# Kernel optimization log

Measured on AMD Instinct MI355X. Metric: run time of the kernel, lower is better.

Reference implementation:

```python
import math
import jax, jax.numpy as jnp
from jax import lax
import numpy as np

D_MODEL = 1024
BATCH = 4
SEQ = 4096
DEPTH = 2
DEC_BATCH = 16
DEC_SEQ = 16
PAST_LEN = 4096

CHUNK = 64
N_A = DEPTH // 2
N_B = DEPTH - N_A
N_MEM = 256
DA_HEADS = 4
DA_QK = 64
DA_V = 2 * DA_QK
DA_W = DA_HEADS * DA_V
SW_HEADS = 8
SW_KV = 2
SW_GROUP = SW_HEADS // SW_KV
SW_HD = 64
SW_W = SW_HEADS * SW_HD
WINDOW = 128
MEM_HEADS = 4
MEM_HD = 128
MEM_W = MEM_HEADS * MEM_HD
MIX_W = DA_W + MEM_W
A_SIZES = (DA_HEADS * 2 * DA_QK, DA_HEADS * 2 * DA_QK, DA_W, DA_W, MEM_W, MEM_W)
B_SIZES = (SW_W, SW_W, MEM_W, MEM_W)
ROPE_THETA = 500000.0
ROT_FRAC = 4
Q_BLOCK = 128
DN_ALPHA = (2 * DEPTH) ** 0.25
DN_BETA = (8 * DEPTH) ** -0.25
LN_EPS = 1e-5
NEG = -1e30


def _split(h, sizes):
    return jnp.split(h, [int(c) for c in np.cumsum(sizes)[:-1]], axis=-1)


def rope_tables(pos):
    half = SW_HD // ROT_FRAC // 2
    inv = ROPE_THETA ** (-jnp.arange(half, dtype=jnp.float32) / half)
    ang = pos.astype(jnp.float32)[:, None] * inv[None, :]
    return jnp.cos(ang), jnp.sin(ang)


def apply_partial_rope(x, cos, sin):
    r = x.shape[-1] // ROT_FRAC
    half = r // 2
    shape = (1, cos.shape[0]) + (1,) * (x.ndim - 3) + (half,)
    c = cos.reshape(shape).astype(x.dtype)
    s = sin.reshape(shape).astype(x.dtype)
    x1, x2, xp = x[..., :half], x[..., half:r], x[..., r:]
    return jnp.concatenate([x1 * c - x2 * s, x2 * c + x1 * s, xp], axis=-1)


def layer_norm(x, g, b):
    xf = x.astype(jnp.float32)
    mu = jnp.mean(xf, -1, keepdims=True)
    var = jnp.mean(jnp.square(xf - mu), -1, keepdims=True)
    return ((xf - mu) * lax.rsqrt(var + LN_EPS) * g.astype(jnp.float32) + b.astype(jnp.float32)).astype(x.dtype)


def head_rms(o, g):
    of = o.astype(jnp.float32)
    return (of * lax.rsqrt(jnp.mean(of * of, -1, keepdims=True) + LN_EPS) * g.astype(jnp.float32)).astype(o.dtype)


def mem_kv(mem, w):
    B = mem.shape[0]
    k, v = jnp.split(mem @ w, 2, axis=-1)
    return k.reshape(B, N_MEM, MEM_HEADS, MEM_HD), v.reshape(B, N_MEM, MEM_HEADS, MEM_HD)


def mem_attend(q, mk, mv):
    s = jnp.einsum('bqhd,bkhd->bhqk', q, mk).astype(jnp.float32) * (MEM_HD ** -0.5)
    p = jax.nn.softmax(s, axis=-1)
    o = jnp.einsum('bhqk,bkhd->bqhd', p.astype(mv.dtype), mv)
    return o.reshape(q.shape[0], q.shape[1], MEM_W)


def diff_attend(q, k, v, mask, lam):
    s = jnp.einsum('bqhcd,bkhcd->bhcqk', q, k).astype(jnp.float32) * (DA_QK ** -0.5)
    if mask is not None:
        s = jnp.where(mask, s, NEG)
    p = jax.nn.softmax(s, axis=-1)
    a = p[:, :, 0] - lam * p[:, :, 1]
    return jnp.einsum('bhqk,bkhd->bqhd', a.astype(v.dtype), v)


def diff_prompt(q, k, v, lam):
    B, S = q.shape[:2]
    nb = S // Q_BLOCK
    qb = q.reshape((B, nb, Q_BLOCK) + q.shape[2:]).swapaxes(0, 1)
    kchunk = jnp.arange(S) // CHUNK

    def one(args):
        qi, i = args
        qchunk = (i * Q_BLOCK + jnp.arange(Q_BLOCK)) // CHUNK
        return diff_attend(qi, k, v, kchunk[None, :] <= qchunk[:, None], lam)

    out = lax.map(one, (qb, jnp.arange(nb)))
    return out.swapaxes(0, 1).reshape(B, S, DA_HEADS, DA_V)


def sink_softmax(s, sinks):
    sk = sinks.astype(jnp.float32).reshape(SW_KV, SW_GROUP)[:, :, None, None]
    sk = jnp.broadcast_to(sk, s.shape[:-1] + (1,))
    return jax.nn.softmax(jnp.concatenate([s, sk], axis=-1), axis=-1)[..., :-1]


def swa_prompt(q, k, v, sinks):
    B, S = q.shape[:2]
    nc = S // CHUNK
    nw = WINDOW // CHUNK
    qc = q.reshape(B, nc, CHUNK, SW_KV, SW_GROUP, SW_HD)
    pad = ((0, 0), (WINDOW, 0), (0, 0), (0, 0))
    kc = jnp.pad(k, pad).reshape(B, nc + nw, CHUNK, SW_KV, SW_HD)
    vc = jnp.pad(v, pad).reshape(B, nc + nw, CHUNK, SW_KV, SW_HD)
    kb = jnp.concatenate([kc[:, j:j + nc] for j in range(nw + 1)], axis=2)
    vb = jnp.concatenate([vc[:, j:j + nc] for j in range(nw + 1)], axis=2)
    s = jnp.einsum('bcqkgd,bcskd->bckgqs', qc, kb).astype(jnp.float32) * (SW_HD ** -0.5)
    blk = jnp.repeat(jnp.arange(nw + 1), CHUNK)[None, :]
    valid = (jnp.arange(nc)[:, None] + blk) >= nw
    s = jnp.where(valid[None, :, None, None, None, :], s, NEG)
    p = sink_softmax(s, sinks)
    o = jnp.einsum('bckgqs,bcskd->bcqkgd', p.astype(v.dtype), vb)
    return o.reshape(B, S, SW_W)


def swa_sample(q, k, v, sinks):
    B, T = q.shape[:2]
    s = jnp.einsum('bqkgd,bskd->bkgqs', q, k).astype(jnp.float32) * (SW_HD ** -0.5)
    p = sink_softmax(s, sinks)
    o = jnp.einsum('bkgqs,bskd->bqkgd', p.astype(v.dtype), v)
    return o.reshape(B, T, SW_W)


def a_project(x, w_in, cos, sin):
    B, T, _ = x.shape
    q, k, v, gd, mq, gm = _split(x @ w_in, A_SIZES)
    q = apply_partial_rope(q.reshape(B, T, DA_HEADS, 2, DA_QK), cos, sin)
    k = apply_partial_rope(k.reshape(B, T, DA_HEADS, 2, DA_QK), cos, sin)
    return q, k, v.reshape(B, T, DA_HEADS, DA_V), gd, mq.reshape(B, T, MEM_HEADS, MEM_HD), gm


def b_project(x, w_in, cos, sin):
    B, T, _ = x.shape
    q, gs, mq, gm = _split(x @ w_in, B_SIZES)
    q = apply_partial_rope(q.reshape(B, T, SW_KV, SW_GROUP, SW_HD), cos, sin)
    return q, gs, mq.reshape(B, T, MEM_HEADS, MEM_HD), gm


def shared_kv(h, w_kv, cos, sin):
    B, T, _ = h.shape
    k, v = jnp.split(h @ w_kv, 2, axis=-1)
    k = apply_partial_rope(k.reshape(B, T, SW_KV, SW_HD), cos, sin)
    return k, v.reshape(B, T, SW_KV, SW_HD)


def diff_finish(od, g, lam_init):
    B, T = od.shape[:2]
    return (head_rms(od, g) * (1.0 - lam_init)).reshape(B, T, DA_W)


def merge(x, o1, g1, o2, g2, w_out, ln_g, ln_b):
    mix = jnp.concatenate([o1 * jax.nn.silu(g1), o2 * jax.nn.silu(g2)], axis=-1)
    return layer_norm(DN_ALPHA * x + mix @ w_out, ln_g, ln_b)


def setup_inputs(seed: int = 0) -> dict:
    key = jax.random.key(seed)
    ks = jax.random.split(key, 24)

    def nrm(k, shape, scale=1.0):
        return jax.random.normal(k, shape, jnp.float32) * scale

    wr = min(WINDOW, PAST_LEN)
    return {
        "x_prompt": nrm(ks[0], (BATCH, SEQ, D_MODEL)),
        "x_sample": nrm(ks[1], (DEC_BATCH, DEC_SEQ, D_MODEL)),
        "mem_prompt": nrm(ks[2], (BATCH, N_MEM, D_MODEL)),
        "cache_diff_k": nrm(ks[3], (N_A, DEC_BATCH, PAST_LEN, DA_HEADS, 2, DA_QK)),
        "cache_diff_v": nrm(ks[4], (N_A, DEC_BATCH, PAST_LEN, DA_HEADS, DA_V)),
        "cache_swa_k": nrm(ks[5], (DEC_BATCH, wr, SW_KV, SW_HD)),
        "cache_swa_v": nrm(ks[6], (DEC_BATCH, wr, SW_KV, SW_HD)),
        "cache_mem_k": nrm(ks[7], (DEPTH, DEC_BATCH, N_MEM, MEM_HEADS, MEM_HD)),
        "cache_mem_v": nrm(ks[8], (DEPTH, DEC_BATCH, N_MEM, MEM_HEADS, MEM_HD)),
        "w_in_a": nrm(ks[9], (N_A, D_MODEL, sum(A_SIZES)), D_MODEL ** -0.5),
        "lam_q1": nrm(ks[10], (N_A, DA_QK), 0.1),
        "lam_k1": nrm(ks[11], (N_A, DA_QK), 0.1),
        "lam_q2": nrm(ks[12], (N_A, DA_QK), 0.1),
        "lam_k2": nrm(ks[13], (N_A, DA_QK), 0.1),
        "diff_norm_g": 1.0 + nrm(ks[14], (N_A, DA_V), 0.02),
        "w_in_b": nrm(ks[15], (N_B, D_MODEL, sum(B_SIZES)), D_MODEL ** -0.5),
        "sinks": nrm(ks[16], (N_B, SW_HEADS), 0.5),
        "w_kv_shared": nrm(ks[17], (D_MODEL, 2 * SW_KV * SW_HD), D_MODEL ** -0.5),
        "w_mem_kv": nrm(ks[18], (DEPTH, D_MODEL, 2 * MEM_W), D_MODEL ** -0.5),
        "w_out": nrm(ks[19], (DEPTH, MIX_W, D_MODEL), MIX_W ** -0.5 * DN_BETA),
        "ln_g": 1.0 + nrm(ks[20], (DEPTH, D_MODEL), 0.02),
        "ln_b": nrm(ks[21], (DEPTH, D_MODEL), 0.02),
    }


def reference(x_prompt, x_sample, mem_prompt, cache_diff_k, cache_diff_v, cache_swa_k, cache_swa_v,
              cache_mem_k, cache_mem_v, w_in_a, lam_q1, lam_k1, lam_q2, lam_k2, diff_norm_g,
              w_in_b, sinks, w_kv_shared, w_mem_kv, w_out, ln_g, ln_b):
    S = x_prompt.shape[1]
    T = x_sample.shape[1]
    P = cache_diff_k.shape[2]
    cos_p, sin_p = rope_tables(jnp.arange(S))
    cos_s, sin_s = rope_tables(P + jnp.arange(T))
    xp, xs = x_prompt, x_sample
    dkp, dvp, dks, dvs, mkp, mvp = [], [], [], [], [], []
    for l in range(DEPTH):
        mk_p, mv_p = mem_kv(mem_prompt, w_mem_kv[l])
        mkp.append(mk_p)
        mvp.append(mv_p)
        mk_s, mv_s = cache_mem_k[l], cache_mem_v[l]
        if l < N_A:
            lam_init = 0.8 - 0.6 * math.exp(-0.3 * l)
            lam = (jnp.exp(jnp.sum(lam_q1[l].astype(jnp.float32) * lam_k1[l].astype(jnp.float32)))
                   - jnp.exp(jnp.sum(lam_q2[l].astype(jnp.float32) * lam_k2[l].astype(jnp.float32)))
                   + lam_init)
            q, k, v, gd, mq, gm = a_project(xp, w_in_a[l], cos_p, sin_p)
            od = diff_finish(diff_prompt(q, k, v, lam), diff_norm_g[l], lam_init)
            om = mem_attend(mq, mk_p, mv_p)
            xp = merge(xp, od, gd, om, gm, w_out[l], ln_g[l], ln_b[l])
            dkp.append(k)
            dvp.append(v)
            q, k, v, gd, mq, gm = a_project(xs, w_in_a[l], cos_s, sin_s)
            kk = jnp.concatenate([cache_diff_k[l].astype(k.dtype), k], axis=1)
            vv = jnp.concatenate([cache_diff_v[l].astype(v.dtype), v], axis=1)
            od = diff_finish(diff_attend(q, kk, vv, None, lam), diff_norm_g[l], lam_init)
            om = mem_attend(mq, mk_s, mv_s)
            xs = merge(xs, od, gd, om, gm, w_out[l], ln_g[l], ln_b[l])
            dks.append(k)
# ... rest of the reference not shown
```

## Files before the change

### kernel.hip

```cpp
#include <hip/hip_runtime.h>
#include <hip/hip_cooperative_groups.h>
#include <cstdio>
#include <cstdint>
namespace cg = cooperative_groups;
namespace pg8 {
#define PG8_LAS __attribute__((address_space(3)))
typedef unsigned short bf16_t;
typedef short bf16x8 __attribute__((ext_vector_type(8)));
typedef float f32x4 __attribute__((ext_vector_type(4)));
typedef unsigned u32x4 __attribute__((ext_vector_type(4)));
constexpr int BM = 256, BK = 64, HALF = 128, HTB = HALF * BK * 2  , STAGE_BYTES = 8 * HTB, NXCD = 8, WGM = 8;

__host__ __device__ __forceinline__ int lds_byte(int r, int c) { const int st = (r >> 4) * 2 + (c >> 5), rr = r & 15, cc = c & 31, ob = rr * 64 + cc * 2; return st * 1024 + (ob ^ (((ob >> 9) & 1) << 5)); }
__host__ __device__ __forceinline__ void stage_rc(int b, int& R, int& C) { const int st = b / 1024, sb = b % 1024, swz = sb ^ (((sb >> 9) & 1) << 5); R = (st >> 1) * 16 + swz / 64; C = (st & 1) * 32 + (swz % 64) / 2; }
__host__ __device__ __forceinline__ int perm32(int rho) { const int n = rho >> 4, i = rho & 15; return 8 * (i >> 2) + 4 * n + (i & 3); }

struct Unit { int pm, pn; };
struct Gemm { const bf16_t* A; const bf16_t* Bt; int M, N, K; };

struct StaticOrder {
    int nM, nN, nwg, G, c;
    __host__ __device__ void init(int M, int N, int G_, int c_) { nM = M / BM; nN = N / BM; nwg = nM * nN; G = G_; c = c_; }
    __host__ __device__ bool next(int i, Unit& u) const {
        const long L = (long)i * G + c; if (L >= nwg) return false;
// ... 163 lines not shown
    static constexpr bool PERM = false, AFTER_DRAIN = false;
    F f;
    __device__ __forceinline__ void operator()(const f32x4 (&acc)[2][2][4][2], const pg8::Unit& u, int wr, int wc, int fr, int fq) const {
#pragma unroll
        for (int ai = 0; ai < 2; ++ai)
#pragma unroll
            for (int m = 0; m < 4; ++m) { const int row = u.pm * 256 + ai * 128 + wr * 64 + m * 16 + fr;
#pragma unroll
                for (int bj = 0; bj < 2; ++bj)
#pragma unroll
                    for (int n = 0; n < 2; ++n) f(row, u.pn * 256 + bj * 128 + wc * 32 + n * 16 + 4 * fq, acc[ai][bj][m][n]); }
    }
};
__device__ __forceinline__ f32x4 rope4(f32x4 v, int col, int pos, const float* rope) {
    f32x4 p; p.x = __shfl_xor(v.x, 32); p.y = __shfl_xor(v.y, 32); p.z = __shfl_xor(v.z, 32); p.w = __shfl_xor(v.w, 32);
    const float* t = rope + ((size_t)pos * 8 + (col & 4)) * 2;
    const f32x4 t0 = *(const f32x4*)t, t1 = *(const f32x4*)(t + 4);
    const float sg = (col & 8) ? 1.f : -1.f;
    f32x4 o; o.x = v.x * t0.x + sg * p.x * t0.y; o.y = v.y * t0.z + sg * p.y * t0.w; o.z = v.z * t1.x + sg * p.z * t1.y; o.w = v.w * t1.z + sg * p.w * t1.w;
    return o;
}
__device__ __forceinline__ void st_bf4(bf16_t* p, f32x4 v) { u32x2 w; w.x = cvtpk(v.x, v.y); w.y = cvtpk(v.z, v.w); *(u32x2*)p = w; }

struct EpiAF {
    bf16_t* PA; float* dout; bf16_t* KS; bf16_t* VS; const float* rope;
    __device__ __forceinline__ void operator()(int row, int col, f32x4 v) const {
        const bool samp = row >= NP; const int rs = row - NP;
        const int pos = samp ? 4096 + (rs & 15) : (row & 4095);
        const int region = col >> 9;
        if (region < 2 && ((col >> 4) & 3) == 0) v = rope4(v, col, pos, rope);
        st_bf4(PA + (size_t)row * NA + col, v);
        if (region == 1 || region == 2) {
            const int c = col & 511;
            if (!samp) *(f32x4*)(dout + (region == 1 ? OFF_DKP : OFF_DVP) + (size_t)row * 512 + c) = v;
            else { *(f32x4*)(dout + (region == 1 ? OFF_DKS : OFF_DVS) + (size_t)rs * 512 + c) = v;
                   st_bf4((region == 1 ? KS : VS) + ((size_t)(rs >> 4) * KSROWS + 4096 + (rs & 15)) * 512 + c, v); }
        }
    }
};
struct EpiMemF {
    bf16_t* MKV; float* dout;
    __device__ __forceinline__ void operator()(int row, int col, f32x4 v) const {
        st_bf4(MKV + (size_t)row * 2048 + col, v);
        const int l = col >> 10, c = col & 1023;
        *(f32x4*)(dout + (c < 512 ? OFF_MKP : OFF_MVP) + (size_t)l * 524288 + (size_t)row * 512 + (c & 511)) = v;
    }
};
struct EpiMergeF {
    const float* base_p; const float* base_s; float* out;
    __device__ __forceinline__ void operator()(int row, int col, f32x4 v) const {
        const float* bp = row < NP ? base_p + (size_t)row * DM + col : base_s + (size_t)(row - NP) * DM + col;
        const f32x4 x = *(const f32x4*)bp;
        *(f32x4*)(out + (size_t)row * DM + col) = x * DN_ALPHA + v;
    }
};
struct EpiBF {
    bf16_t* PB; float* dout; bf16_t* KSW; bf16_t* VSW; const float* rope;
    __device__ __forceinline__ void operator()(int row, int col, f32x4 v) const {
        const bool samp = row >= NP; const int rs = row - NP;
        const int t = samp ? (rs & 15) : (row & 4095);
        const int pos = samp ? 4096 + t : t;
        const bool isk = col >= 2048 && col < 2176;
        if ((col < 512 || isk) && ((col >> 4) & 3) == 0) v = rope4(v, col, pos, rope);
        st_bf4(PB + (size_t)row * NB + col, v);
        if (col >= 2048) {
            const int cc = col & 127;
            if (!samp) { if (t >= 3968) *(f32x4*)(dout + (isk ? OFF_SKP : OFF_SVP) + ((size_t)(row >> 12) * 128 + (t - 3968)) * 128 + cc) = v; }
            else { const int b = rs >> 4;
                   *(f32x4*)(dout + (isk ? OFF_SKS : OFF_SVS) + ((size_t)b * 128 + 112 + t) * 128 + cc) = v;
                   st_bf4((isk ? KSW : VSW) + ((size_t)b * SWROWS + 128 + t) * 128 + cc, v); }
        }
    }
};

namespace att {
constexpr int SHM_V = 16384, SHM_K = 16384;
#define KSWZ(row, colB) ((row) * 256 + ((colB) ^ (((row) & 7) << 4)))
#define SBAR() __builtin_amdgcn_sched_barrier(0)
__device__ __forceinline__ int v_st(int k, int c) { const int kk = (k & ~0xC) | ((k & 4) << 1) | ((k & 8) >> 1); return ((kk >> 3) * 4 + (c >> 5)) * 512 + ((kk & 7) * 32 + (c & 31)) * 2; }
__device__ __forceinline__ int v_rd_base(int lane) { return ((lane & 3) << 3) | (((lane >> 2) & 3) << 6) | (((lane >> 4) & 1) << 5) | (((lane >> 5) & 1) << 8); }
constexpr int v_rd_off(int d0, int ks, int half) { return d0 * 512 + ks * 4096 + half * 2048; }
template <int OFF> __device__ __forceinline__ s16x4 tr_read(int vb) {
    s16x4 r; asm volatile("ds_read_b64_tr_b16 %0, %1 offset:%2" : "=&v"(r) : "v"(vb), "i"(OFF) : "memory"); return r;
}
template <int D0> __device__ __forceinline__ void pv_one(f32x16& od, int vb, bf16x8 pa0, bf16x8 pa1, bf16x8 pa2, bf16x8 pa3) {
    const s16x4 l0 = tr_read<v_rd_off(D0, 0, 0)>(vb), h0 = tr_read<v_rd_off(D0, 0, 1)>(vb), l1 = tr_read<v_rd_off(D0, 1, 0)>(vb), h1 = tr_read<v_rd_off(D0, 1, 1)>(vb);
    const s16x4 l2 = tr_read<v_rd_off(D0, 2, 0)>(vb), h2 = tr_read<v_rd_off(D0, 2, 1)>(vb), l3 = tr_read<v_rd_off(D0, 3, 0)>(vb), h3 = tr_read<v_rd_off(D0, 3, 1)>(vb);
    asm volatile("s_waitcnt lgkmcnt(0)" ::: "memory"); SBAR();
#define PK(L, H) (bf16x8){L[0], L[1], L[2], L[3], H[0], H[1], H[2], H[3]}
    od = __builtin_amdgcn_mfma_f32_32x32x16_bf16(PK(l0, h0), pa0, od, 0, 0, 0);
    od = __builtin_amdgcn_mfma_f32_32x32x16_bf16(PK(l1, h1), pa1, od, 0, 0, 0);
    od = __builtin_amdgcn_mfma_f32_32x32x16_bf16(PK(l2, h2), pa2, od, 0, 0, 0);
    od = __builtin_amdgcn_mfma_f32_32x32x16_bf16(PK(l3, h3), pa3, od, 0, 0, 0);
#undef PK
}
__device__ __forceinline__ void partialSM(f32x16& p0, f32x16& p1, float& m_reg, float& alpha, float C, float thr) {
    float pmax = p0[0];
#pragma unroll
    for (int r = 1; r < 16; ++r) pmax = fmaxf(pmax, p0[r]);
#pragma unroll
    for (int r = 0; r < 16; ++r) pmax = fmaxf(pmax, p1[r]);
    { auto rr = __builtin_amdgcn_permlane32_swap(__float_as_uint(pmax), __float_as_uint(pmax), false, false);
      pmax = fmaxf(__uint_as_float(rr[0]), __uint_as_float(rr[1])); }
    float mn;
    if (__all(pmax - m_reg <= thr)) { mn = m_reg; alpha = 1.f; }
    else { mn = fmaxf(m_reg, pmax); alpha = __builtin_amdgcn_exp2f((m_reg - mn) * C); m_reg = mn; }
    const float mnC = -mn * C;
#pragma unroll
    for (int r = 0; r < 16; ++r) p0[r] = __builtin_amdgcn_exp2f(fmaf(p0[r], C, mnC));
#pragma unroll
    for (int r = 0; r < 16; ++r) p1[r] = __builtin_amdgcn_exp2f(fmaf(p1[r], C, mnC));
}
__device__ __forceinline__ void finishSM(f32x16& p0, f32x16& p1, float alpha, float& l_reg, bf16x8& pa0, bf16x8& pa1, bf16x8& pa2, bf16x8& pa3) {
    float ps = 0;
#pragma unroll
    for (int r = 0; r < 16; ++r) ps += p0[r];
#pragma unroll
    for (int r = 0; r < 16; ++r) ps += p1[r];
    { auto rr = __builtin_amdgcn_permlane32_swap(__float_as_uint(ps), __float_as_uint(ps), false, false);
      ps = __uint_as_float(rr[0]) + __uint_as_float(rr[1]); }
    l_reg = l_reg * alpha + ps;
#define PK4(P, BASE, OUT) do { unsigned a0 = cvtpk(P[BASE + 0], P[BASE + 1]), a1 = cvtpk(P[BASE + 2], P[BASE + 3]);   \
    unsigned b0 = cvtpk(P[BASE + 4], P[BASE + 5]), b1 = cvtpk(P[BASE + 6], P[BASE + 7]);                              \
    auto r0 = __builtin_amdgcn_permlane32_swap(a0, b0, false, false); auto r1 = __builtin_amdgcn_permlane32_swap(a1, b1, false, false); \
    u32x4 w = {r0[0], r1[0], r0[1], r1[1]}; OUT = *reinterpret_cast<bf16x8*>(&w); } while (0)
    PK4(p0, 0, pa0); PK4(p0, 8, pa1); PK4(p1, 0, pa2); PK4(p1, 8, pa3);
#undef PK4
}
template <int QS, bool PVHALF>
__device__ __forceinline__ void attn_core(LAS unsigned char* lds, const bf16_t* Kb, long ldk, const bf16_t* Vb, long ldv, int NT, int nkeys,
                                          const bf16_t* qptr, int wNT, int kcoffB, int pvsel, float C, float thr, f32x16 (&o)[4], float& m_reg, float& l_reg) {
    const int tid = threadIdx.x, lane = tid & 63, r32 = lane & 31, hi = lane >> 5;
    LAS unsigned char* V_lds = lds; LAS unsigned char* K_lds = lds + 2 * SHM_V;
    bf16x8 qr[QS];
#pragma unroll
    for (int d0 = 0; d0 < QS; ++d0) qr[d0] = *(const bf16x8*)(qptr + d0 * 16);
#pragma unroll
    for (int d = 0; d < 4; ++d) o[d] = f32x16{};
    m_reg = -1e30f; l_reg = 0.f;
    const int sr = tid >> 4, sc = (tid & 15) * 8;
    const int vst0 = v_st(sr, sc), vst1 = v_st(32 + sr, sc), kst0 = KSWZ(sr, sc * 2), kst1 = KSWZ(32 + sr, sc * 2);
    const int vb0 = (int)(uintptr_t)V_lds + v_rd_base(lane);
    const bf16_t* kg = Kb + (long)sr * ldk + sc; const bf16_t* vg = Vb + (long)sr * ldv + sc;
    bf16x8 sk0, sk1, sv0, sv1;
#define SLOAD(t) do { const bf16_t* kp_ = kg + (long)(t) * 64 * ldk; const bf16_t* vp_ = vg + (long)(t) * 64 * ldv; \
    sk0 = *(const bf16x8*)kp_; sk1 = *(const bf16x8*)(kp_ + 32 * ldk); sv0 = *(const bf16x8*)vp_; sv1 = *(const bf16x8*)(vp_ + 32 * ldv); } while (0)
#define SWRITE(bf) do { *(LAS bf16x8*)(V_lds + (bf) * SHM_V + vst0) = sv0; *(LAS bf16x8*)(V_lds + (bf) * SHM_V + vst1) = sv1; \
    *(LAS bf16x8*)(K_lds + (bf) * SHM_K + kst0) = sk0; *(LAS bf16x8*)(K_lds + (bf) * SHM_K + kst1) = sk1; } while (0)
    SLOAD(0); SWRITE(0); __syncthreads();
    for (int j = 0; j < NT; ++j) {
        const int cur = j & 1;
        if (j + 1 < NT) SLOAD(j + 1);
        if (j < wNT) {
            f32x16 p0 = f32x16{}, p1 = f32x16{};
            const LAS unsigned char* Ks = K_lds + cur * SHM_K;
#pragma unroll
            for (int d0 = 0; d0 < QS; ++d0) { const int cb = kcoffB + (d0 * 16 + hi * 8) * 2;
                const bf16x8 b0 = *(const LAS bf16x8*)(Ks + KSWZ(r32, cb));
                const bf16x8 b1 = *(const LAS bf16x8*)(Ks + KSWZ(32 + r32, cb));
                p0 = __builtin_amdgcn_mfma_f32_32x32x16_bf16(b0, qr[d0], p0, 0, 0, 0);
                p1 = __builtin_amdgcn_mfma_f32_32x32x16_bf16(b1, qr[d0], p1, 0, 0, 0); }
            if ((j + 1) * 64 > nkeys) { const int kb = j * 64 + 4 * hi;
#pragma unroll
                for (int r = 0; r < 16; ++r) { const int kv = kb + (r & 3) + 8 * (r >> 2); if (kv >= nkeys) p0[r] = -1e30f; if (kv + 32 >= nkeys) p1[r] = -1e30f; } }
            float alpha; bf16x8 pa0, pa1, pa2, pa3;
            partialSM(p0, p1, m_reg, alpha, C, thr);
            finishSM(p0, p1, alpha, l_reg, pa0, pa1, pa2, pa3);
            if (__any(alpha < 1.f)) {
#pragma unroll
                for (int d = 0; d < (PVHALF ? 2 : 4); ++d)
#pragma unroll
                    for (int r = 0; r < 16; ++r) o[d][r] *= alpha; }
            const int vb = vb0 + cur * SHM_V;
            if constexpr (!PVHALF) { pv_one<0>(o[0], vb, pa0, pa1, pa2, pa3); pv_one<1>(o[1], vb, pa0, pa1, pa2, pa3); pv_one<2>(o[2], vb, pa0, pa1, pa2, pa3); pv_one<3>(o[3], vb, pa0, pa1, pa2, pa3); }
            else { if (pvsel == 0) { pv_one<0>(o[0], vb, pa0, pa1, pa2, pa3); pv_one<1>(o[1], vb, pa0, pa1, pa2, pa3); }
                   else { pv_one<2>(o[0], vb, pa0, pa1, pa2, pa3); pv_one<3>(o[1], vb, pa0, pa1, pa2, pa3); } }
        }
        if (j + 1 < NT) SWRITE(cur ^ 1);
        __syncthreads();
    }
#undef SLOAD
#undef SWRITE
}

struct Ctx { LAS unsigned char* lds; int lane, wid, r32, hi; };

template <int ND> __device__ __forceinline__ void store_gated(const f32x16 (&o)[4], float scale, const bf16_t* gate, bf16_t* out, int hi) {
#pragma unroll
    for (int d = 0; d < ND; ++d)
#pragma unroll
        for (int g = 0; g < 4; ++g) { const int dv = 32 * d + 8 * g + 4 * hi;
            const u32x2 gt = *(const u32x2*)(gate + dv);
            f32x4 v; v.x = o[d][4 * g] * scale * silu(bflo(gt.x)); v.y = o[d][4 * g + 1] * scale * silu(bfhi(gt.x));
            v.z = o[d][4 * g + 2] * scale * silu(bflo(gt.y)); v.w = o[d][4 * g + 3] * scale * silu(bfhi(gt.y));
            st_bf4(out + dv, v); }
}

__device__ __forceinline__ void diff_unit(const Ctx& cx, bool samp, int b, int h, int qb, const bf16_t* PA, const bf16_t* KS, const bf16_t* VS, bf16_t* MIX, const float* gnorm, float lam) {
    const int c = cx.wid >> 2, rb = cx.wid & 3;
    long row; bool valid; int NT, wNT, nkeys; const bf16_t* Kb; const bf16_t* Vb; long ldk;
    if (!samp) { row = (long)b * 4096 + qb * 128 + rb * 32 + cx.r32; valid = true; NT = 2 * qb + 2; wNT = 2 * qb + 1 + (rb >> 1); nkeys = NT * 64;
                 Kb = PA + (size_t)b * 4096 * NA + 512 + h * 128; Vb = Kb + 512; ldk = NA; }
    else { row = NP + b * 16 + (cx.r32 < 15 ? cx.r32 : 15); valid = (rb == 0) && cx.r32 < 16; NT = 65; wNT = (rb == 0) ? 65 : 0; nkeys = 4112;
           Kb = KS + (size_t)b * KSROWS * 512 + h * 128; Vb = VS + (size_t)b * KSROWS * 512 + h * 128; ldk = 512; }
    const bf16_t* qptr = PA + (size_t)row * NA + h * 128 + c * 64 + cx.hi * 8;
    f32x16 o[4]; float m, l;
    attn_core<4, false>(cx.lds, Kb, ldk, Vb, ldk, NT, nkeys, qptr, wNT, c * 128, 0, C64, THR64, o, m, l);
    const float inv = l > 0.f ? 1.f / l : 0.f;
    LAS float* xch = (LAS float*)cx.lds + rb * 4096;
    if (c == 1) {
#pragma unroll
        for (int d = 0; d < 4; ++d)
#pragma unroll
            for (int r = 0; r < 16; ++r) xch[(d * 16 + r) * 64 + cx.lane] = o[d][r] * inv; }
    __syncthreads();
    if (c == 0) {
        float ss = 0.f;
#pragma unroll
        for (int d = 0; d < 4; ++d)
#pragma unroll
            for (int r = 0; r < 16; ++r) { const float od = o[d][r] * inv - lam * xch[(d * 16 + r) * 64 + cx.lane]; o[d][r] = od; ss += od * od; }
        ss += __shfl_xor(ss, 32);
        const float rms = rsqrtf(ss * (1.f / 128.f) + 1e-5f) * 0.8f;
        if (valid) {
            const bf16_t* gate = PA + (size_t)row * NA + 1536 + h * 128; bf16_t* out = MIX + (size_t)row * DM + h * 128;
#pragma unroll
            for (int d = 0; d < 4; ++d)
#pragma unroll
                for (int g = 0; g < 4; ++g) { const int dv = 32 * d + 8 * g + 4 * cx.hi;
                    const f32x4 gn = *(const f32x4*)(gnorm + dv); const u32x2 gt = *(const u32x2*)(gate + dv);
                    f32x4 v; v.x = o[d][4 * g] * rms * gn.x * silu(bflo(gt.x)); v.y = o[d][4 * g + 1] * rms * gn.y * silu(bfhi(gt.x));
                    v.z = o[d][4 * g + 2] * rms * gn.z * silu(bflo(gt.y)); v.w = o[d][4 * g + 3] * rms * gn.w * silu(bfhi(gt.y));
                    st_bf4(out + dv, v); }
        }
    }
    __syncthreads();
}
__device__ __forceinline__ void mem_unit(const Ctx& cx, bool samp, int b, int h, int qb, const bf16_t* P, int ldp, int qcol, int gcol,
                                         const bf16_t* Kb, const bf16_t* Vb, long ldk, bf16_t* MIX) {
    long row; bool valid; int wNT;
    if (!samp) { row = (long)b * 4096 + qb * 256 + cx.wid * 32 + cx.r32; valid = true; wNT = 4; }
    else { row = NP + b * 16 + (cx.r32 < 15 ? cx.r32 : 15); valid = (cx.wid == 0) && cx.r32 < 16; wNT = (cx.wid == 0) ? 4 : 0; }
    const bf16_t* qptr = P + (size_t)row * ldp + qcol + h * 128 + cx.hi * 8;
    f32x16 o[4]; float m, l;
    attn_core<8, false>(cx.lds, Kb, ldk, Vb, ldk, 4, 256, qptr, wNT, 0, 0, C128, THR128, o, m, l);
    const float inv = l > 0.f ? 1.f / l : 0.f;
    if (valid) store_gated<4>(o, inv, P + (size_t)row * ldp + gcol + h * 128, MIX + (size_t)row * DM + 512 + h * 128, cx.hi);
}
__device__ __forceinline__ void swa_unit(const Ctx& cx, bool samp, int b, int c, int half, const bf16_t* PB, const bf16_t* KSW, const bf16_t* VSW, bf16_t* MIX, const float* sinks) {
    const int head = cx.wid, kv = cx.wid >> 2;
    long row; bool valid; int NT, nkeys; const bf16_t* Kb; const bf16_t* Vb; long ldk;
    if (!samp) { row = (long)b * 4096 + c * 64 + half * 32 + cx.r32; valid = true; const int c0 = c > 2 ? c - 2 : 0; NT = c - c0 + 1; nkeys = NT * 64;
                 Kb = PB + ((size_t)b * 4096 + c0 * 64) * NB + 2048; Vb = Kb + 128; ldk = NB; }
    else { row = NP + b * 16 + (cx.r32 < 15 ? cx.r32 : 15); valid = cx.r32 < 16; NT = 3; nkeys = 144;
           Kb = KSW + (size_t)b * SWROWS * 128; Vb = VSW + (size_t)b * SWROWS * 128; ldk = 128; }
    const bf16_t* qptr = PB + (size_t)row * NB + head * 64 + cx.hi * 8;
    f32x16 o[4]; float m, l;
    attn_core<4, true>(cx.lds, Kb, ldk, Vb, ldk, NT, nkeys, qptr, NT, kv * 128, kv, C64, THR64, o, m, l);
    const float lt = l + __builtin_amdgcn_exp2f(sinks[head] * LOG2E - m * C64);
    const float inv = 1.f / lt;
    if (valid) store_gated<2>(o, inv, PB + (size_t)row * NB + 512 + head * 64, MIX + (size_t)row * DM + head * 64, cx.hi);
}
#undef KSWZ
#undef SBAR
}

__device__ __forceinline__ float wave_sum(float v) {
#pragma unroll
    for (int o = 1; o < 64; o <<= 1) v += __shfl_xor(v, o);
    return v;
}
__device__ __forceinline__ void p0_transpose_item(const float* W, int K, int N, bf16_t* WT, int row_off, LAS float* scr, int item, int lane) {
    const int nblk = N / 32, kb = item / nblk, nb = item % nblk, k0 = 64 * kb, n0 = 32 * nb;
#pragma unroll 8
    for (int i = 0; i < 32; ++i) { const int kk = 2 * i + (lane >> 5); scr[kk * 33 + (lane & 31)] = W[(size_t)(k0 + kk) * N + n0 + (lane & 31)]; }
    asm volatile("s_waitcnt lgkmcnt(0)" ::: "memory");
    const int c = lane & 7;
#pragma unroll
    for (int j = 0; j < 4; ++j) { const int n = (lane >> 3) + 8 * j; const LAS float* s = scr + (8 * c) * 33 + n;
        u32x4 o; o.x = cvtpk(s[0 * 33], s[1 * 33]); o.y = cvtpk(s[2 * 33], s[3 * 33]); o.z = cvtpk(s[4 * 33], s[5 * 33]); o.w = cvtpk(s[6 * 33], s[7 * 33]);
        *(u32x4*)(WT + (size_t)(row_off + n0 + n) * K + k0 + 8 * c) = o; }
    asm volatile("s_waitcnt lgkmcnt(0)" ::: "memory");
}
__device__ __forceinline__ void ln_rows(const float* zin, float* fout, bf16_t* bout, const float* g, const float* bta, int gw, int NGW, int lane) {
    f32x4 g4[4], b4[4];
#pragma unroll
    for (int j = 0; j < 4; ++j) { g4[j] = *(const f32x4*)(g + 4 * lane + 256 * j); b4[j] = *(const f32x4*)(bta + 4 * lane + 256 * j); }
    for (int m = gw; m < MA; m += NGW) {
        const float* zr = zin + (size_t)m * DM + 4 * lane;
        f32x4 v[4]; float s = 0.f;
#pragma unroll
        for (int j = 0; j < 4; ++j) { v[j] = *(const f32x4*)(zr + 256 * j); s += (v[j].x + v[j].y) + (v[j].z + v[j].w); }
        const float mean = wave_sum(s) * (1.f / DM); float s2 = 0.f;
#pragma unroll
        for (int j = 0; j < 4; ++j) { v[j] = v[j] - mean; s2 += (v[j].x * v[j].x + v[j].y * v[j].y) + (v[j].z * v[j].z + v[j].w * v[j].w); }
        const float rstd = rsqrtf(wave_sum(s2) * (1.f / DM) + 1e-5f);
#pragma unroll
        for (int j = 0; j < 4; ++j) { const f32x4 y = v[j] * rstd * g4[j] + b4[j];
            *(f32x4*)(fout + (size_t)m * DM + 4 * lane + 256 * j) = y;
            if (bout) st_bf4(bout + (size_t)m * DM + 4 * lane + 256 * j, y); }
    }
}

struct Args { const float* in[22]; float* out; unsigned char* ws; int ph_lo, ph_hi; };
constexpr int NWAVES = 8, NPHASE = 9;

__global__ void __launch_bounds__(NWAVES * 64, 2) yoco_fwd(Args a) {
    extern __shared__ __attribute__((aligned(16))) unsigned char lds_raw[];
    LAS unsigned char* lds = (LAS unsigned char*)lds_raw;
    volatile LAS unsigned* MISC = (volatile LAS unsigned*)(lds + LDS_RING);
    cg::grid_group grid = cg::this_grid();
    const int tid = threadIdx.x, lane = tid & 63, wave = __builtin_amdgcn_readfirstlane(tid >> 6);
    const int G = gridDim.x, gw = blockIdx.x * NWAVES + wave, NGW = G * NWAVES;
    const long gtid = (long)blockIdx.x * (NWAVES * 64) + tid, NTHR = (long)G * (NWAVES * 64);
    unsigned char* ws = a.ws; float* dout = a.out;
    unsigned* ctl = (unsigned*)(ws + WS_CTL);
    float* ROPE = (float*)(ws + WS_ROPE);
    bf16_t* WA_t = (bf16_t*)(ws + WS_WA); bf16_t* WB_t = (bf16_t*)(ws + WS_WB); bf16_t* WM_t = (bf16_t*)(ws + WS_WM); bf16_t* WO_t = (bf16_t*)(ws + WS_WO);
    bf16_t* MEMB = (bf16_t*)(ws + WS_MEMB); bf16_t* MKV = (bf16_t*)(ws + WS_MKV); bf16_t* CMK = (bf16_t*)(ws + WS_CMK); bf16_t* CMV = (bf16_t*)(ws + WS_CMV);
    bf16_t* KSW = (bf16_t*)(ws + WS_KSW); bf16_t* VSW = (bf16_t*)(ws + WS_VSW); bf16_t* XA = (bf16_t*)(ws + WS_XA); bf16_t* XB = XA;
    bf16_t* MIX = (bf16_t*)(ws + WS_MIX); float* Z0 = (float*)(ws + WS_Z0); bf16_t* PA = (bf16_t*)(ws + WS_PA); bf16_t* PB = PA;
    bf16_t* KS = (bf16_t*)(ws + WS_KS); bf16_t* VS = (bf16_t*)(ws + WS_VS);
    const int lo = a.ph_lo, hi_ph = a.ph_hi;
#define IN(k) (lo <= (k) && (k) < hi_ph)
#define SEAM(k) do { if (IN(k) && IN((k) + 1)) grid.sync(); } while (0)
    att::Ctx cx; cx.lds = lds; cx.lane = lane; cx.wid = wave; cx.r32 = lane & 31; cx.hi = lane >> 5;

    if (IN(0)) {
        LAS float* scr = (LAS float*)(lds + wave * 16384);
        for (int it = gw; it < 4736; it += NGW) {
            int r = it;
            if (r < 1536) { p0_transpose_item(a.in[9], DM, NA, WA_t, 0, scr, r, lane); continue; } r -= 1536;
            if (r < 1024) { p0_transpose_item(a.in[15], DM, 2048, WB_t, 0, scr, r, lane); continue; } r -= 1024;
            if (r < 128) { p0_transpose_item(a.in[17], DM, 256, WB_t, 2048, scr, r, lane); continue; } r -= 128;
            if (r < 1024) { const int l = r >> 9; p0_transpose_item(a.in[18] + (size_t)l * DM * DM, DM, DM, WM_t, l * 1024, scr, r & 511, lane); continue; } r -= 1024;
            { const int l = r >> 9; p0_transpose_item(a.in[19] + (size_t)l * DM * DM, DM, DM, WO_t, l * 1024, scr, r & 511, lane); }
        }
        for (long i = gtid; i < 2097152; i += NTHR) cvt8(a.in[0] + i * 8, XA + i * 8);
        for (long i = gtid; i < 32768; i += NTHR) cvt8(a.in[1] + i * 8, XA + (size_t)NP * DM + i * 8);
        for (long i = gtid; i < 131072; i += NTHR) cvt8(a.in[2] + i * 8, MEMB + i * 8);
        for (long i = gtid; i < 4194304; i += NTHR) { const long b = i >> 18, r = i & 262143; const size_t d = (size_t)b * KSROWS * 512 + r * 8;
            cvt8(a.in[3] + i * 8, KS + d); cvt8(a.in[4] + i * 8, VS + d); }
        for (long i = gtid; i < 524288; i += NTHR) { cvt8(a.in[7] + i * 8, CMK + i * 8); cvt8(a.in[8] + i * 8, CMV + i * 8); }
        for (long i = gtid; i < 32768; i += NTHR) { const long b = i >> 11, r = i & 2047; const size_t d = (size_t)b * SWROWS * 128 + r * 8;
            cvt8(a.in[5] + i * 8, KSW + d); cvt8(a.in[6] + i * 8, VSW + d);
            const int rw = (int)(r >> 4);
            if (rw >= 16) { const size_t od = ((size_t)b * 128 + rw - 16) * 128 + (r & 15) * 8;
                *(f32x4*)(dout + OFF_SKS + od) = *(const f32x4*)(a.in[5] + i * 8); *(f32x4*)(dout + OFF_SKS + od + 4) = *(const f32x4*)(a.in[5] + i * 8 + 4);
                *(f32x4*)(dout + OFF_SVS + od) = *(const f32x4*)(a.in[6] + i * 8); *(f32x4*)(dout + OFF_SVS + od + 4) = *(const f32x4*)(a.in[6] + i * 8 + 4); } }
        for (long i = gtid; i < 49152; i += NTHR) { const long b = i / 3072, r = i % 3072; const size_t d = ((size_t)b * KSROWS + 4112) * 512 + r * 8;
            *(u32x4*)(KS + d) = (u32x4){0u, 0u, 0u, 0u}; *(u32x4*)(VS + d) = (u32x4){0u, 0u, 0u, 0u}; }
        for (long i = gtid; i < 12288; i += NTHR) { const long b = i / 768, r = i % 768; const size_t d = ((size_t)b * SWROWS + 144) * 128 + r * 8;
            *(u32x4*)(KSW + d) = (u32x4){0u, 0u, 0u, 0u}; *(u32x4*)(VSW + d) = (u32x4){0u, 0u, 0u, 0u}; }
        for (long i = gtid; i < 4112 * 8; i += NTHR) { const int pos = (int)(i >> 3), fi = (int)(i & 7);
            const double inv = fi == 0 ? 1.0 : fi == 1 ? 0.19392274474868576 : fi == 2 ? 0.03760603093086393 : fi == 3 ? 0.007292664737217109 :
                               fi == 4 ? 0.001414213562373095 : fi == 5 ? 0.0002742481756762073 : fi == 6 ? 5.318295896944988e-05 : 1.031338537721246e-05;
            const double rev = (double)pos * inv * 0.15915494309189535; const float fr = (float)(rev - __builtin_rint(rev));
            ROPE[i * 2] = __builtin_amdgcn_cosf(fr); ROPE[i * 2 + 1] = __builtin_amdgcn_sinf(fr); }
    }
    SEAM(0);
    if (IN(1)) {
        { pg8::Gemm g{MEMB, WM_t, 1024, 2048, DM}; pg8::StaticOrder S; S.init(1024, 2048, G, (int)((blockIdx.x + G / 2) % G));
          EpiWrap<EpiMemF> E{{MKV, dout}};
          pg8::gemm_phase<EpiWrap<EpiMemF>, pg8::StaticOrder, true, true>(lds, g, S, E); }
        { pg8::Gemm g{XA, WA_t, MA, NA, DM}; pg8::StaticOrder S; S.init(MA, NA, G, (int)blockIdx.x);
          EpiWrap<EpiAF> E{{PA, dout, KS, VS, ROPE}};
          pg8::gemm_phase<EpiWrap<EpiAF>, pg8::StaticOrder, true, true>(lds, g, S, E); }
    }
    SEAM(1);
    if (IN(2)) {
        float s1 = 0.f, s2 = 0.f;
        for (int i = 0; i < 64; ++i) { s1 += a.in[10][i] * a.in[11][i]; s2 += a.in[12][i] * a.in[13][i]; }
        const float lam = __expf(s1) - __expf(s2) + 0.2f;
        for (;;) {
            if (tid == 0) MISC[0] = atomicAdd(ctl, 1u);
            __syncthreads(); const unsigned u = MISC[0]; __syncthreads();
            if (u >= 896u) break;
            if (u < 576u) { const bool samp = u < 64u; const unsigned v = samp ? u : u - 64u;
                const int b = samp ? (int)(v >> 2) : (int)((v & 15u) >> 2), h = (int)(v & 3u), qb = samp ? 0 : 31 - (int)(v >> 4);
                att::diff_unit(cx, samp, b, h, qb, PA, KS, VS, MIX, a.in[14], lam); }
            else { const bool samp = u >= 832u; const unsigned v = samp ? u - 832u : u - 576u;
                const int b = samp ? (int)(v >> 2) : (int)(v >> 6), h = samp ? (int)(v & 3u) : (int)((v >> 4) & 3u), qb = samp ? 0 : (int)(v & 15u);
                const bf16_t* Kb = samp ? CMK + ((size_t)b * 256) * 512 + h * 128 : MKV + ((size_t)b * 256) * 2048 + h * 128;
                const bf16_t* Vb = samp ? CMV + ((size_t)b * 256) * 512 + h * 128 : Kb + 512;
                att::mem_unit(cx, samp, b, h, qb, PA, NA, 2048, 2560, Kb, Vb, samp ? 512 : 2048, MIX); }
        }
    }
    SEAM(2);
    if (IN(3)) {
        pg8::Gemm g{MIX, WO_t, MA, DM, DM}; pg8::StaticOrder S; S.init(MA, DM, G, (int)blockIdx.x);
        EpiWrap<EpiMergeF> E{{a.in[0], a.in[1], Z0}};
        pg8::gemm_phase<EpiWrap<EpiMergeF>, pg8::StaticOrder, true, true>(lds, g, S, E);
    }
    SEAM(3);
    if (IN(4)) ln_rows(Z0, Z0, XB, a.in[20], a.in[21], gw, NGW, lane);
    SEAM(4);
    if (IN(5)) {
        pg8::Gemm g{XB, WB_t, MA, NB, DM}; pg8::StaticOrder S; S.init(MA, NB, G, (int)blockIdx.x);
        EpiWrap<EpiBF> E{{PB, dout, KSW, VSW, ROPE}};
        pg8::gemm_phase<EpiWrap<EpiBF>, pg8::StaticOrder, true, true>(lds, g, S, E);
    }
    SEAM(5);
    if (IN(6)) {
        for (;;) {
            if (tid == 0) MISC[0] = atomicAdd(ctl + 64, 1u);
            __syncthreads(); const unsigned u = MISC[0]; __syncthreads();
            if (u >= 848u) break;
            if (u < 320u) { const bool samp = u >= 256u; const unsigned v = samp ? u - 256u : u;
                const int b = samp ? (int)(v >> 2) : (int)(v >> 6), h = samp ? (int)(v & 3u) : (int)((v >> 4) & 3u), qb = samp ? 0 : (int)(v & 15u);
                const bf16_t* Kb = samp ? CMK + ((size_t)(16 + b) * 256) * 512 + h * 128 : MKV + ((size_t)b * 256) * 2048 + 1024 + h * 128;
                const bf16_t* Vb = samp ? CMV + ((size_t)(16 + b) * 256) * 512 + h * 128 : Kb + 512;
                att::mem_unit(cx, samp, b, h, qb, PB, NB, 1024, 1536, Kb, Vb, samp ? 512 : 2048, MIX); }
            else { const bool samp = u >= 832u; const unsigned v = samp ? u - 832u : u - 320u;
                const int b = samp ? (int)v : (int)(v >> 7), c = samp ? 0 : (int)((v >> 1) & 63u), half = samp ? 0 : (int)(v & 1u);
                att::swa_unit(cx, samp, b, c, half, PB, KSW, VSW, MIX, a.in[16]); }
        }
    }
    SEAM(6);
    if (IN(7)) {
        pg8::Gemm g{MIX, WO_t + (size_t)DM * DM, MA, DM, DM}; pg8::StaticOrder S; S.init(MA, DM, G, (int)blockIdx.x);
        EpiWrap<EpiMergeF> E{{Z0, Z0 + (size_t)NP * DM, dout}};
        pg8::gemm_phase<EpiWrap<EpiMergeF>, pg8::StaticOrder, true, true>(lds, g, S, E);
    }
    SEAM(7);
    if (IN(8)) ln_rows(dout, dout, nullptr, a.in[20] + DM, a.in[21] + DM, gw, NGW, lane);
#undef IN
#undef SEAM
}

#ifndef MK_N_LAUNCHES
#define MK_N_LAUNCHES 1
#endif
extern "C" void kernel_launch(void* const* d_in, const int* in_sizes, int n_in, void* d_out, int out_size, void* d_ws, size_t ws_size, hipStream_t stream) {
    static int grid = 0;
    if (grid == 0) {
        if (n_in != 22 || ws_size < WS_END) { fprintf(stderr, "kernel_launch: unexpected n_in %d / ws %zu\n", n_in, ws_size); grid = -1; return; }
        int dev = 0, cus = 0, per_cu = 0;
        if (hipGetDevice(&dev) != hipSuccess || hipDeviceGetAttribute(&cus, hipDeviceAttributeMultiprocessorCount, dev) != hipSuccess) { grid = -1; return; }
        if (hipFuncSetAttribute((const void*)yoco_fwd, hipFuncAttributeMaxDynamicSharedMemorySize, LDS_BYTES) != hipSuccess) { fprintf(stderr, "kernel_launch: hipFuncSetAttribute failed\n"); grid = -1; return; }
        if (hipOccupancyMaxActiveBlocksPerMultiprocessor(&per_cu, (const void*)yoco_fwd, NWAVES * 64, LDS_BYTES) != hipSuccess || per_cu < 1) { fprintf(stderr, "kernel_launch: occupancy query says %d\n", per_cu); per_cu = 1; }
        (void)hipGetLastError();
        grid = cus;
    }
    if (grid < 0) return;
    (void)hipMemsetAsync((char*)d_ws + WS_CTL, 0, 4096, stream);
    Args a{};
    for (int i = 0; i < 22; ++i) a.in[i] = (const float*)d_in[i];
    a.out = (float*)d_out; a.ws = (unsigned char*)d_ws;
#if MK_N_LAUNCHES == 1
    a.ph_lo = 0; a.ph_hi = NPHASE;
    void* args[] = {&a};
    hipError_t e = hipLaunchCooperativeKernel((const void*)yoco_fwd, dim3(grid), dim3(NWAVES * 64), args, LDS_BYTES, stream);
    if (e != hipSuccess) fprintf(stderr, "kernel_launch: cooperative launch failed: %s (grid %d)\n", hipGetErrorString(e), grid);
#else
    for (int p = 0; p < NPHASE; ++p) { a.ph_lo = p; a.ph_hi = p + 1; hipLaunchKernelGGL(yoco_fwd, dim3(grid), dim3(NWAVES * 64), LDS_BYTES, stream, a); }
#endif
}
```

Before: 1.164 ms.

## Replace grid.sync with hierarchical per-XCD atomic barrier between phases

Replaces cooperative-groups grid.sync at every phase seam except the first with a custom two-level barrier. Blocks first sync within their XCD counter, then one leader per XCD syncs on a global counter. This is meant to cut cross-die atomic traffic and barrier latency, at the cost of hand-written memory fences, spin-wait timeouts and a larger control-area memset. It also adds a PROBE_DUP option that re-launches phases in multi-launch mode, with per-repetition work counters.

```diff
diff --git a/kernel.hip b/kernel.hip
--- a/kernel.hip
+++ b/kernel.hip
@@ -489,7 +489,75 @@
     }
 }
 
-struct Args { const float* in[22]; float* out; unsigned char* ws; int ph_lo, ph_hi; };
+#define XB_TMO      128
+#define XB_XCNT(j)  (256  + 64 * (j))
+#define XB_XSUB(j)  (1280 + 64 * (j))
+#define XB_XGEN(j)  (2304 + 64 * (j))
+#define XB_TOP      3328
+#define XB_TOPGEN   3392
+#define XCD_BAR_WORDS 3456
+#define XB_SPIN_CAP (1u << 18)
+
+__device__ __forceinline__ unsigned xb_ld(unsigned* p)              { return __hip_atomic_load(p, __ATOMIC_RELAXED, __HIP_MEMORY_SCOPE_AGENT); }
+__device__ __forceinline__ unsigned xb_add(unsigned* p, unsigned v) { return __hip_atomic_fetch_add(p, v, __ATOMIC_RELAXED, __HIP_MEMORY_SCOPE_AGENT); }
+__device__ __forceinline__ unsigned xb_xcc_id() { return (unsigned)__builtin_amdgcn_s_getreg((3 << 11) | 20) & 0xFu; }
+#define XB_SPIN(cond, bar) do { unsigned _sp = 0; while (cond) { __builtin_amdgcn_s_sleep(1); \
+    if ((++_sp & 255u) == 0u) { if (xb_ld(&(bar)[XB_TMO])) break; if (_sp > XB_SPIN_CAP) { atomicAdd(&(bar)[XB_TMO], 1u); break; } } } } while (0)
+
+struct XcdBarrier {
+    unsigned* bar; unsigned x;
+    volatile LAS unsigned* st;
+};
+
+__device__ __forceinline__ XcdBarrier xcd_barrier_post(unsigned* bar, volatile LAS unsigned* st) {
+    XcdBarrier b; b.bar = bar; b.x = xb_xcc_id(); b.st = st;
+    if (threadIdx.x == 0) (void)xb_add(&bar[XB_XCNT(b.x)], 1u);
+    return b;
+}
+__device__ __forceinline__ void xcd_barrier_complete(unsigned* bar, unsigned x, unsigned& nloc, unsigned& nx) {
+    const unsigned G = gridDim.x * gridDim.y * gridDim.z;
+    unsigned sum, cnt, mine, sp = 0u;
+    for (;;) {
+        sum = 0u; cnt = 0u; mine = 0u;
+#pragma unroll
+        for (unsigned j = 0; j < 16; ++j) { const unsigned c = xb_ld(&bar[XB_XCNT(j)]); sum += c; cnt += (c > 0u) ? 1u : 0u; mine = (j == x) ? c : mine; }
+        if (sum == G) break;
+        __builtin_amdgcn_s_sleep(1);
+        if ((++sp & 255u) == 0u) { if (xb_ld(&bar[XB_TMO])) break; if (sp > XB_SPIN_CAP) { atomicAdd(&bar[XB_TMO], 1u); break; } }
+    }
+    nloc = mine > 0u ? mine : 1u; nx = cnt > 0u ? cnt : 1u;
+}
+
+__device__ __forceinline__ void xcd_barrier(const XcdBarrier& b) {
+    asm volatile("s_waitcnt vmcnt(0)" ::: "memory");
+    __syncthreads();
+    if (threadIdx.x == 0) {
+        unsigned* bar = b.bar;
+        __builtin_amdgcn_s_waitcnt(0);
+        unsigned nloc = b.st[0], nx = b.st[1];
+        if (nloc == 0u) { xcd_barrier_complete(bar, b.x, nloc, nx); b.st[0] = nloc; b.st[1] = nx; }
+        const unsigned old = xb_add(&bar[XB_XSUB(b.x)], 1u);
+        const unsigned gen = old / nloc;
+        if (old + 1u == (gen + 1u) * nloc) {
+            __builtin_amdgcn_fence(__ATOMIC_RELEASE, "agent");
+            asm volatile("s_waitcnt vmcnt(0)" ::: "memory");
+            const unsigned og = xb_add(&bar[XB_TOP], 1u);
+            const unsigned tg = og / nx;
+            if (og + 1u == (tg + 1u) * nx) xb_add(&bar[XB_TOPGEN], 1u);
+            else XB_SPIN(xb_ld(&bar[XB_TOPGEN]) == tg, bar);
+            __builtin_amdgcn_fence(__ATOMIC_ACQUIRE, "agent");
+            xb_add(&bar[XB_XGEN(b.x)], 1u);
+            asm volatile("s_waitcnt vmcnt(0)" ::: "memory");
+        } else {
+            XB_SPIN(xb_ld(&bar[XB_XGEN(b.x)]) == gen, bar);
+            __builtin_amdgcn_fence(__ATOMIC_ACQUIRE, "agent");
+            asm volatile("s_waitcnt vmcnt(0)" ::: "memory");
+        }
+    }
+    __syncthreads();
+}
+
+struct Args { const float* in[22]; float* out; unsigned char* ws; int ph_lo, ph_hi, rep, pad; };
 constexpr int NWAVES = 8, NPHASE = 9;
 
 __global__ void __launch_bounds__(NWAVES * 64, 2) yoco_fwd(Args a) {
@@ -510,7 +578,10 @@
     bf16_t* KS = (bf16_t*)(ws + WS_KS); bf16_t* VS = (bf16_t*)(ws + WS_VS);
     const int lo = a.ph_lo, hi_ph = a.ph_hi;
 #define IN(k) (lo <= (k) && (k) < hi_ph)
-#define SEAM(k) do { if (IN(k) && IN((k) + 1)) grid.sync(); } while (0)
+    if (tid < 64) MISC[tid] = 0u;
+    __syncthreads();
+    XcdBarrier xbar = xcd_barrier_post(ctl + 1024, MISC + 8);
+#define SEAM(k) do { if (IN(k) && IN((k) + 1)) { if ((k) == 0) grid.sync(); else xcd_barrier(xbar); } } while (0)
     att::Ctx cx; cx.lds = lds; cx.lane = lane; cx.wid = wave; cx.r32 = lane & 31; cx.hi = lane >> 5;
 
     if (IN(0)) {
@@ -560,7 +631,7 @@
         for (int i = 0; i < 64; ++i) { s1 += a.in[10][i] * a.in[11][i]; s2 += a.in[12][i] * a.in[13][i]; }
         const float lam = __expf(s1) - __expf(s2) + 0.2f;
         for (;;) {
-            if (tid == 0) MISC[0] = atomicAdd(ctl, 1u);
+            if (tid == 0) MISC[0] = atomicAdd(ctl + 128 * a.rep, 1u);
             __syncthreads(); const unsigned u = MISC[0]; __syncthreads();
             if (u >= 896u) break;
             if (u < 576u) { const bool samp = u < 64u; const unsigned v = samp ? u : u - 64u;
@@ -590,7 +661,7 @@
     SEAM(5);
     if (IN(6)) {
         for (;;) {
-            if (tid == 0) MISC[0] = atomicAdd(ctl + 64, 1u);
+            if (tid == 0) MISC[0] = atomicAdd(ctl + 64 + 128 * a.rep, 1u);
             __syncthreads(); const unsigned u = MISC[0]; __syncthreads();
             if (u >= 848u) break;
             if (u < 320u) { const bool samp = u >= 256u; const unsigned v = samp ? u - 256u : u;
@@ -617,6 +688,9 @@
 
 #ifndef MK_N_LAUNCHES
 #define MK_N_LAUNCHES 1
+#endif
+#ifndef PROBE_DUP
+#define PROBE_DUP 0
 #endif
 extern "C" void kernel_launch(void* const* d_in, const int* in_sizes, int n_in, void* d_out, int out_size, void* d_ws, size_t ws_size, hipStream_t stream) {
     static int grid = 0;
@@ -630,7 +704,7 @@
         grid = cus;
     }
     if (grid < 0) return;
-    (void)hipMemsetAsync((char*)d_ws + WS_CTL, 0, 4096, stream);
+    (void)hipMemsetAsync((char*)d_ws + WS_CTL, 0, 65536, stream);
     Args a{};
     for (int i = 0; i < 22; ++i) a.in[i] = (const float*)d_in[i];
     a.out = (float*)d_out; a.ws = (unsigned char*)d_ws;
@@ -640,6 +714,7 @@
     hipError_t e = hipLaunchCooperativeKernel((const void*)yoco_fwd, dim3(grid), dim3(NWAVES * 64), args, LDS_BYTES, stream);
     if (e != hipSuccess) fprintf(stderr, "kernel_launch: cooperative launch failed: %s (grid %d)\n", hipGetErrorString(e), grid);
 #else
-    for (int p = 0; p < NPHASE; ++p) { a.ph_lo = p; a.ph_hi = p + 1; hipLaunchKernelGGL(yoco_fwd, dim3(grid), dim3(NWAVES * 64), LDS_BYTES, stream, a); }
+    for (int p = 0; p < NPHASE; ++p) { a.ph_lo = p; a.ph_hi = p + 1;
+        for (int r = 0; r < 1 + ((PROBE_DUP >> p) & 1); ++r) { a.rep = r; hipLaunchKernelGGL(yoco_fwd, dim3(grid), dim3(NWAVES * 64), LDS_BYTES, stream, a); } }
 #endif
 }
```

Result: faster. 971.9 us (-16.5%).
